# Performance work log

Measured on AMD Instinct MI355X. Metric: run time of the kernel, lower is better.

## Reference

```python
import math
import jax, jax.numpy as jnp
from jax import lax

D_MODEL = 2048
BATCH = 4
SEQ = 4096
DEPTH = 2

GRID_W = 64
CTX_LEN = 256
ATTN_WIDTH = D_MODEL // 2
DA_HEAD_DIM = 128
DA_HEADS = ATTN_WIDTH // (2 * DA_HEAD_DIM)
SSM_WIDTH = D_MODEL // 4
SSM_GROUP = 16
SSM_GROUPS = SSM_WIDTH // SSM_GROUP
SSM_STATE = 64
FOURIER_WIDTH = D_MODEL - ATTN_WIDTH - SSM_WIDTH
FOURIER_HEADS = 4
FOURIER_GROUP = FOURIER_WIDTH // FOURIER_HEADS
MIX_WIDTH = ATTN_WIDTH + SSM_WIDTH + FOURIER_WIDTH
IN_WIDTH = 3 * ATTN_WIDTH + SSM_WIDTH + FOURIER_WIDTH
D_FF = -(-8 * D_MODEL // (3 * 256)) * 256
N_MOD = 6
Q_BLOCK = 128
ROPE_BASE = 10000.0
ROPE_PAIRS = DA_HEAD_DIM // 4
NORM_EPS = 1e-6
SUBLN_EPS = 1e-5
DT_MIN = 1e-3
DT_MAX = 1e-1
C_SCALE = 0.5


def rmsnorm(x, g, eps=NORM_EPS):
    xf = x.astype(jnp.float32)
    y = xf * lax.rsqrt(jnp.mean(xf * xf, axis=-1, keepdims=True) + eps)
    return (y * g.astype(jnp.float32)).astype(x.dtype)


def rope_tables(n_tokens):
    rows = n_tokens // GRID_W
    r = jnp.broadcast_to(jnp.arange(rows, dtype=jnp.float32)[:, None], (rows, GRID_W)).reshape(-1)
    col = jnp.broadcast_to(jnp.arange(GRID_W, dtype=jnp.float32)[None, :], (rows, GRID_W)).reshape(-1)
    inv = ROPE_BASE ** (-jnp.arange(ROPE_PAIRS, dtype=jnp.float32) / ROPE_PAIRS)
    ang = jnp.stack([r[:, None] * inv, col[:, None] * inv], axis=1)
    return jnp.cos(ang), jnp.sin(ang)


def apply_rope2d(x, cos, sin):
    b, t, h, m, d = x.shape
    xf = x.astype(jnp.float32).reshape(b, t, h, m, 2, 2, ROPE_PAIRS)
    x1, x2 = xf[..., 0, :], xf[..., 1, :]
    cs = cos[None, :, None, None]
    sn = sin[None, :, None, None]
    out = jnp.stack([x1 * cs - x2 * sn, x2 * cs + x1 * sn], axis=-2)
    return out.reshape(b, t, h, m, d).astype(x.dtype)


def diff_attend(q, k, v, lam):
    s = jnp.einsum('bqhcd,bkhcd->bhcqk', q, k).astype(jnp.float32) * (DA_HEAD_DIM ** -0.5)
    p = jax.nn.softmax(s, axis=-1)
    a = p[:, :, 0] - lam * p[:, :, 1]
    return jnp.einsum('bhqk,bkhe->bqhe', a.astype(v.dtype), v)


def diff_attention(q, k, v, qc, kc, vc, lam_q1, lam_k1, lam_q2, lam_k2, g_subln, lam_init, cos, sin, need_ctx):
    f32 = jnp.float32
    b, t = q.shape[:2]
    lam = (jnp.exp(jnp.sum(lam_q1.astype(f32) * lam_k1.astype(f32)))
           - jnp.exp(jnp.sum(lam_q2.astype(f32) * lam_k2.astype(f32))) + lam_init)
    q = apply_rope2d(q, cos, sin)
    k = apply_rope2d(k, cos, sin)
    k_all = jnp.concatenate([kc, k], axis=1)
    v_all = jnp.concatenate([vc, v], axis=1)
    nq = t // Q_BLOCK
    qb = q.reshape(b, nq, Q_BLOCK, DA_HEADS, 2, DA_HEAD_DIM).swapaxes(0, 1)
    o = lax.map(lambda blk: diff_attend(blk, k_all, v_all, lam), qb)
    o = o.swapaxes(0, 1).reshape(b, t, DA_HEADS, 2 * DA_HEAD_DIM)

    def finish(o_):
        return (rmsnorm(o_, g_subln, SUBLN_EPS) * (1.0 - lam_init)).reshape(o_.shape[0], o_.shape[1], ATTN_WIDTH)

    out = finish(o)
    out_c = finish(diff_attend(qc, kc, vc, lam)) if need_ctx else None
    return out, out_c


def _scan_combine(left, right):
    a1, b1 = left
    a2, b2 = right
    return a1 * a2, a2 * b1 + b2


def linear_recurrence(a_bar, bu, reverse):
    a_full = jnp.broadcast_to(a_bar, bu.shape)
    return lax.associative_scan(_scan_combine, (a_full, bu), reverse=reverse, axis=1)[1]


def s5_bidirectional(u, uc, a_re, a_im, log_dt, b_re, b_im, c_re, c_im, d_skip, w_glu, b_glu, need_ctx):
    f32 = jnp.float32
    bsz, t = u.shape[:2]
    ug = u.astype(f32).reshape(bsz, t, SSM_GROUPS, SSM_GROUP)
    ucg = uc.astype(f32).reshape(bsz, uc.shape[1], SSM_GROUPS, SSM_GROUP)
    dsk = d_skip.astype(f32).reshape(SSM_GROUPS, SSM_GROUP)
    y = dsk * ug
    yc = dsk * ucg if need_ctx else None
    u_cplx = ug.astype(jnp.complex64)
    uc_cplx = ucg.astype(jnp.complex64)
    for direction in range(2):
        rev = direction == 1
        lam_a = lax.complex(a_re[direction].astype(f32), a_im[direction].astype(f32))
        dt = jnp.exp(log_dt[direction].astype(f32))[:, None]
        a_bar = jnp.exp(lam_a * dt)
        b_bar = ((a_bar - 1.0) / lam_a)[:, :, None] * lax.complex(b_re[direction].astype(f32), b_im[direction].astype(f32))
        c_mat = lax.complex(c_re[direction].astype(f32), c_im[direction].astype(f32))
        h_ctx = linear_recurrence(a_bar, jnp.einsum('btgh,gph->btgp', uc_cplx, b_bar), rev)
        h0 = h_ctx[:, 0] if rev else h_ctx[:, -1]
        bu = jnp.einsum('btgh,gph->btgp', u_cplx, b_bar)
        edge = -1 if rev else 0
        bu = bu.at[:, edge].add(a_bar * h0)
        h = linear_recurrence(a_bar, bu, rev)
        y = y + jnp.real(jnp.einsum('btgp,ghp->btgh', h, c_mat))
        if need_ctx:
            yc = yc + jnp.real(jnp.einsum('btgp,ghp->btgh', h_ctx, c_mat))

    def glu(yy):
        g = jax.nn.gelu(yy.reshape(yy.shape[0], yy.shape[1], SSM_WIDTH))
        return g * jax.nn.sigmoid(g @ w_glu.astype(f32) + b_glu.astype(f32))

    out = glu(y).astype(u.dtype)
    out_c = glu(yc).astype(uc.dtype) if need_ctx else None
    return out, out_c


def fourier_mix(u, w_four, b_four):
    bsz, t = u.shape[:2]
    ug = u.astype(jnp.float32).reshape(bsz, t, FOURIER_HEADS, FOURIER_GROUP)
    mixed = jnp.real(jnp.fft.fft2(ug, axes=(1, 3), norm='ortho')).astype(u.dtype)
    out = jnp.einsum('btgc,gcd->btgd', mixed, w_four) + b_four
    return out.reshape(bsz, t, FOURIER_WIDTH)


def split_in(z):
    b, t = z.shape[:2]
    q = z[..., :ATTN_WIDTH].reshape(b, t, DA_HEADS, 2, DA_HEAD_DIM)
    k = z[..., ATTN_WIDTH:2 * ATTN_WIDTH].reshape(b, t, DA_HEADS, 2, DA_HEAD_DIM)
    v = z[..., 2 * ATTN_WIDTH:3 * ATTN_WIDTH].reshape(b, t, DA_HEADS, 2 * DA_HEAD_DIM)
    u_ssm = z[..., 3 * ATTN_WIDTH:3 * ATTN_WIDTH + SSM_WIDTH]
    u_four = z[..., 3 * ATTN_WIDTH + SSM_WIDTH:]
    return q, k, v, u_ssm, u_four


def swiglu(h, w_gate, w_up, w_down):
    return (jax.nn.silu(h @ w_gate) * (h @ w_up)) @ w_down


def setup_inputs(seed: int = 0) -> dict:
    key = jax.random.key(seed)
    ks = jax.random.split(key, 32)
    f32 = jnp.float32
    L, D, G, P, H = DEPTH, D_MODEL, SSM_GROUPS, SSM_STATE, SSM_GROUP

    def nrm(k, shape, scale):
        return jax.random.normal(k, shape, f32) * scale

    n_idx = jnp.arange(P, dtype=f32)
    return {
        'x': nrm(ks[0], (BATCH, SEQ, D), 1.0),
        'c': nrm(ks[1], (BATCH, D), 1.0),
        'ctx': nrm(ks[2], (BATCH, CTX_LEN, D), 1.0),
        'c_ctx': nrm(ks[3], (D,), 1.0),
        'w_mod': nrm(ks[4], (L, D, N_MOD * D), D ** -0.5),
        'b_mod': nrm(ks[5], (L, N_MOD * D), 0.01),
        'g_mix_pre': 1.0 + nrm(ks[6], (L, D), 0.02),
        'g_mix_post': 1.0 + nrm(ks[7], (L, D), 0.02),
        'g_ffn_pre': 1.0 + nrm(ks[8], (L, D), 0.02),
        'g_ffn_post': 1.0 + nrm(ks[9], (L, D), 0.02),
        'w_in': nrm(ks[10], (L, D, IN_WIDTH), D ** -0.5),
        'w_out': nrm(ks[11], (L, MIX_WIDTH, D), MIX_WIDTH ** -0.5),
        'lam_q1': nrm(ks[12], (L, DA_HEAD_DIM), 0.1),
        'lam_k1': nrm(ks[13], (L, DA_HEAD_DIM), 0.1),
        'lam_q2': nrm(ks[14], (L, DA_HEAD_DIM), 0.1),
        'lam_k2': nrm(ks[15], (L, DA_HEAD_DIM), 0.1),
        'g_subln': 1.0 + nrm(ks[16], (L, 2 * DA_HEAD_DIM), 0.02),
        'ssm_a_re': -0.5 + nrm(ks[17], (L, 2, G, P), 0.01),
        'ssm_a_im': math.pi * n_idx + nrm(ks[18], (L, 2, G, P), 0.01),
        'ssm_log_dt': jax.random.uniform(ks[19], (L, 2, G), f32, minval=math.log(DT_MIN), maxval=math.log(DT_MAX)),
        'ssm_b_re': nrm(ks[20], (L, 2, G, P, H), (2 * H) ** -0.5),
        'ssm_b_im': nrm(ks[21], (L, 2, G, P, H), (2 * H) ** -0.5),
        'ssm_c_re': nrm(ks[22], (L, 2, G, H, P), C_SCALE),
        'ssm_c_im': nrm(ks[23], (L, 2, G, H, P), C_SCALE),
        'ssm_d': nrm(ks[24], (L, SSM_WIDTH), 1.0),
        'w_glu': nrm(ks[25], (L, SSM_WIDTH, SSM_WIDTH), SSM_WIDTH ** -0.5),
        'b_glu': nrm(ks[26], (L, SSM_WIDTH), 0.01),
        'w_four': nrm(ks[27], (L, FOURIER_HEADS, FOURIER_GROUP, FOURIER_GROUP), FOURIER_GROUP ** -0.5),
        'b_four': nrm(ks[28], (L, FOURIER_HEADS, FOURIER_GROUP), 0.01),
        'w_gate': nrm(ks[29], (L, D, D_FF), D ** -0.5),
        'w_up': nrm(ks[30], (L, D, D_FF), D ** -0.5),
        'w_down': nrm(ks[31], (L, D_FF, D), D_FF ** -0.5),
    }


def reference(x, c, ctx, c_ctx, w_mod, b_mod, g_mix_pre, g_mix_post, g_ffn_pre, g_ffn_post, w_in, w_out,
              lam_q1, lam_k1, lam_q2, lam_k2, g_subln, ssm_a_re, ssm_a_im, ssm_log_dt, ssm_b_re, ssm_b_im,
              ssm_c_re, ssm_c_im, ssm_d, w_glu, b_glu, w_four, b_four, w_gate, w_up, w_down):
    n_tok = x.shape[1]
    cos, sin = rope_tables(n_tok)
    xl, xc = x, ctx
    for l in range(DEPTH):
        need_ctx = l < DEPTH - 1
        lam_init = 0.8 - 0.6 * math.exp(-0.3 * l)
        m = (jax.nn.silu(c) @ w_mod[l] + b_mod[l]).reshape(c.shape[0], 1, N_MOD, D_MODEL)
        mc = (jax.nn.silu(c_ctx) @ w_mod[l] + b_mod[l]).reshape(1, 1, N_MOD, D_MODEL)

        h = rmsnorm(xl, g_mix_pre[l]) * (1.0 + m[:, :, 1]) + m[:, :, 0]
        hc = rmsnorm(xc, g_mix_pre[l]) * (1.0 + mc[:, :, 1]) + mc[:, :, 0]
        q, k, v, u_ssm, u_four = split_in(h @ w_in[l])
        qc, kc, vc, uc_ssm, uc_four = split_in(hc @ w_in[l])
        att, att_c = diff_attention(q, k, v, qc, kc, vc, lam_q1[l], lam_k1[l], lam_q2[l], lam_k2[l],
                                    g_subln[l], lam_init, cos, sin, need_ctx)
        ssm, ssm_c = s5_bidirectional(u_ssm, uc_ssm, ssm_a_re[l], ssm_a_im[l], ssm_log_dt[l], ssm_b_re[l],
                                      ssm_b_im[l], ssm_c_re[l], ssm_c_im[l], ssm_d[l], w_glu[l], b_glu[l], need_ctx)
        four = fourier_mix(u_four, w_four[l], b_four[l])
        mix = jnp.concatenate([att, ssm, four], axis=-1) @ w_out[l]
        xl = xl + m[:, :, 2] * rmsnorm(mix, g_mix_post[l])

        f = swiglu(rmsnorm(xl, g_ffn_pre[l]) * (1.0 + m[:, :, 4]) + m[:, :, 3], w_gate[l], w_up[l], w_down[l])
        xl = xl + m[:, :, 5] * rmsnorm(f, g_ffn_post[l])

        if need_ctx:
            four_c = fourier_mix(uc_four, w_four[l], b_four[l])
            mix_c = jnp.concatenate([att_c, ssm_c, four_c], axis=-1) @ w_out[l]
            xc = xc + mc[:, :, 2] * rmsnorm(mix_c, g_mix_post[l])
            fc = swiglu(rmsnorm(xc, g_ffn_pre[l]) * (1.0 + mc[:, :, 4]) + mc[:, :, 3], w_gate[l], w_up[l], w_down[l])
            xc = xc + mc[:, :, 5] * rmsnorm(fc, g_ffn_post[l])
    return xl
```

## Files before the change

kernel.hip:

```cpp
#include <hip/hip_runtime.h>
#include <hip/hip_cooperative_groups.h>
#include <cstdio>
#include <cstdint>
namespace cg = cooperative_groups;

typedef unsigned short bf16_t;
using bf16x8 = __attribute__((ext_vector_type(8))) short;
using s16x4  = __attribute__((ext_vector_type(4))) short;
using f32x4  = __attribute__((ext_vector_type(4))) float;
using f32x16 = __attribute__((ext_vector_type(16))) float;
using u32x4  = __attribute__((ext_vector_type(4))) unsigned;
using u32x2  = __attribute__((ext_vector_type(2))) unsigned;
#define LAS __attribute__((address_space(3)))

constexpr int NB = 4, SEQ = 4096, CTXL = 256, TPB = SEQ + CTXL  , TT = NB * TPB  ;
constexpr int DM = 2048, NIN = 4608, DFF = 5632, NMODC = 6 * DM  ;
constexpr int NTHREADS = 512, SHM_BYTES = 131072;

constexpr size_t al256(size_t x) { return (x + 255) / 256 * 256; }
constexpr size_t OFF_X    = 0;
constexpr size_t OFF_WIN  = OFF_X + (size_t)TT * DM * 4;
constexpr size_t OFF_WOUT = OFF_WIN + (size_t)NIN * DM * 2;
constexpr size_t OFF_WGU  = OFF_WOUT + (size_t)DM * DM * 2;
constexpr size_t OFF_WD   = OFF_WGU + (size_t)2 * DFF * DM * 2;
// ... 441 lines not shown
      for (int j = 0; j < 8; ++j) { const float ph = (float)((k * (t0 + j)) & 4095) * (1.f / 4096.f); v[j] = (part ? __builtin_amdgcn_sinf(ph) : __builtin_amdgcn_cosf(ph)) * (1.f / 64.f); }
      u32x4 w = {cvtpk(v[0], v[1]), cvtpk(v[2], v[3]), cvtpk(v[4], v[5]), cvtpk(v[6], v[7])}; *(u32x4*)(DL + i * 8) = w; }
    bf16_t* DC = (bf16_t*)(p.ws + OFF_DFTC);
    for (long i = c.gtid; i < 2L * 256 * 32; i += c.nthr) { const int part = (int)(i >> 13), k = (int)((i >> 5) & 255), t0 = (int)(i & 31) * 8; float v[8];
#pragma unroll
      for (int j = 0; j < 8; ++j) { const float ph = (float)((k * (t0 + j)) & 255) * (1.f / 256.f); v[j] = (part ? __builtin_amdgcn_sinf(ph) : __builtin_amdgcn_cosf(ph)) * (1.f / 16.f); }
      u32x4 w = {cvtpk(v[0], v[1]), cvtpk(v[2], v[3]), cvtpk(v[4], v[5]), cvtpk(v[6], v[7])}; *(u32x4*)(DC + i * 8) = w; }
  }
  {
    float* W = (float*)(p.ws + OFF_WCS);
    for (long i = c.gtid; i < 2L * 2 * 4 * 128 * 128; i += c.nthr) { const int d = (int)(i & 127), cc = (int)((i >> 7) & 127), g = (int)((i >> 14) & 3), cs = (int)((i >> 16) & 1), l = (int)(i >> 17);
      const float* wf = p.w_four + ((size_t)(l * 4 + g) * 128) * 128 + d; float a = 0.f;
      for (int j = 0; j < 128; ++j) { const float ph = (float)((j * cc) & 127) * (1.f / 128.f); a += (cs ? __builtin_amdgcn_sinf(ph) : __builtin_amdgcn_cosf(ph)) * wf[(size_t)j * 128]; }
      W[i] = a * 0.08838834764831845f; }
  }
}

__device__ __forceinline__ void reduce_mod(const Params& p, const Ctx& c) {
  const float* MP = (const float*)(p.ws + OFF_MP); float* MOD = (float*)(p.ws + OFF_MOD);
  for (long o = c.gtid; o < 5L * 24576; o += c.nthr) { const int v = (int)(o / 24576), gc = (int)(o % 24576), l = gc / NMODC, col = gc % NMODC;
    float a = p.b_mod[gc];
#pragma unroll
    for (int ks = 0; ks < 16; ++ks) a += MP[((size_t)ks * 5 + v) * 24576 + gc];
    MOD[(size_t)(l * 5 + v) * NMODC + col] = a; }
}

__device__ __forceinline__ void prenorm_row(const f32x4 (&x)[8], float rinv, const float* g, const float* sc, const float* sh, bf16_t* dst, int lane) {
#pragma unroll
  for (int i = 0; i < 8; ++i) { const int col = (lane + 64 * i) * 4; const f32x4 gg = *(const f32x4*)(g + col), s1 = *(const f32x4*)(sc + col), s0 = *(const f32x4*)(sh + col);
    const f32x4 y = (x[i] * rinv * gg) * (s1 + 1.f) + s0; u32x2 o = {cvtpk(y[0], y[1]), cvtpk(y[2], y[3])}; *(u32x2*)(dst + col) = o; }
}
__device__ __forceinline__ float sumsq8(const f32x4 (&x)[8]) { float s = 0.f;
#pragma unroll
  for (int i = 0; i < 8; ++i) s += x[i][0] * x[i][0] + x[i][1] * x[i][1] + x[i][2] * x[i][2] + x[i][3] * x[i][3];
  return wave_sum(s); }

__device__ __forceinline__ const float* xrow_src(const Params& p, int l, int b, int t, int row) {
  if (l != 0) return (const float*)(p.ws + OFF_X) + (size_t)row * DM;
  const float* base = t < CTXL ? p.ctx : p.x; const size_t off = t < CTXL ? ((size_t)b * CTXL + t) * DM : ((size_t)b * SEQ + (t - CTXL)) * DM; return base + off;
}
__device__ __forceinline__ void phase_prenorm(const Params& p, const Ctx& c, int l) {
  bf16_t* Hn = (bf16_t*)(p.ws + OFF_HN);
  for (int row = c.gwave; row < TT; row += c.nwave) { const int b = row / TPB, t = row % TPB, v = t < CTXL ? 4 : b;
    f32x4 x[8]; const f32x4* xr = (const f32x4*)xrow_src(p, l, b, t, row);
#pragma unroll
    for (int i = 0; i < 8; ++i) x[i] = xr[c.lane + 64 * i];
    const float rinv = rsqrtf(sumsq8(x) * (1.f / DM) + 1e-6f);
    prenorm_row(x, rinv, p.g_mix_pre + (size_t)l * DM, modp(p, l, v, 1), modp(p, l, v, 0), Hn + (size_t)row * DM, c.lane); }
}
__device__ __forceinline__ void phase_postmix(const Params& p, const Ctx& c, int l, bool last) {
  float* X = (float*)(p.ws + OFF_X); const bf16_t* MIX = (const bf16_t*)(p.ws + OFF_Z1); bf16_t* Hn = (bf16_t*)(p.ws + OFF_HN);
  for (int row = c.gwave; row < TT; row += c.nwave) { const int b = row / TPB, t = row % TPB, v = t < CTXL ? 4 : b; if (last && t < CTXL) continue;
    f32x4 m[8], x[8]; const u32x2* mr = (const u32x2*)(MIX + (size_t)row * DM); f32x4* xr = (f32x4*)(X + (size_t)row * DM); const f32x4* xs = (const f32x4*)xrow_src(p, l, b, t, row);
#pragma unroll
    for (int i = 0; i < 8; ++i) { const u32x2 w = mr[c.lane + 64 * i]; m[i] = (f32x4){__uint_as_float(w[0] << 16), __uint_as_float(w[0] & 0xffff0000u), __uint_as_float(w[1] << 16), __uint_as_float(w[1] & 0xffff0000u)}; x[i] = xs[c.lane + 64 * i]; }
    const float r1 = rsqrtf(sumsq8(m) * (1.f / DM) + 1e-6f); const float* gp = p.g_mix_post + (size_t)l * DM; const float* m2 = modp(p, l, v, 2);
#pragma unroll
    for (int i = 0; i < 8; ++i) { const int col = (c.lane + 64 * i) * 4; x[i] += *(const f32x4*)(m2 + col) * (m[i] * r1 * *(const f32x4*)(gp + col)); xr[c.lane + 64 * i] = x[i]; }
    const float r2 = rsqrtf(sumsq8(x) * (1.f / DM) + 1e-6f);
    prenorm_row(x, r2, p.g_ffn_pre + (size_t)l * DM, modp(p, l, v, 4), modp(p, l, v, 3), Hn + (size_t)row * DM, c.lane); }
}
__device__ __forceinline__ void phase_postffn(const Params& p, const Ctx& c, int l, bool last) {
  float* X = (float*)(p.ws + OFF_X); const bf16_t* F = (const bf16_t*)(p.ws + OFF_Z1); bf16_t* Hn = (bf16_t*)(p.ws + OFF_HN);
  for (int row = c.gwave; row < TT; row += c.nwave) { const int b = row / TPB, t = row % TPB, v = t < CTXL ? 4 : b; if (last && t < CTXL) continue;
    f32x4 m[8], x[8]; const u32x2* mr = (const u32x2*)(F + (size_t)row * DM); f32x4* xr = (f32x4*)(X + (size_t)row * DM);
#pragma unroll
    for (int i = 0; i < 8; ++i) { const u32x2 w = mr[c.lane + 64 * i]; m[i] = (f32x4){__uint_as_float(w[0] << 16), __uint_as_float(w[0] & 0xffff0000u), __uint_as_float(w[1] << 16), __uint_as_float(w[1] & 0xffff0000u)}; x[i] = xr[c.lane + 64 * i]; }
    const float r1 = rsqrtf(sumsq8(m) * (1.f / DM) + 1e-6f); const float* gp = p.g_ffn_post + (size_t)l * DM; const float* m5 = modp(p, l, v, 5);
#pragma unroll
    for (int i = 0; i < 8; ++i) { const int col = (c.lane + 64 * i) * 4; x[i] += *(const f32x4*)(m5 + col) * (m[i] * r1 * *(const f32x4*)(gp + col)); }
    if (last) { f32x4* o = (f32x4*)(p.out + ((size_t)b * SEQ + (t - CTXL)) * DM);
#pragma unroll
      for (int i = 0; i < 8; ++i) o[c.lane + 64 * i] = x[i]; }
    else {
#pragma unroll
      for (int i = 0; i < 8; ++i) xr[c.lane + 64 * i] = x[i];
      const float r2 = rsqrtf(sumsq8(x) * (1.f / DM) + 1e-6f);
      prenorm_row(x, r2, p.g_mix_pre + (size_t)(l + 1) * DM, modp(p, l + 1, v, 1), modp(p, l + 1, v, 0), Hn + (size_t)row * DM, c.lane); } }
}

typedef f32x4 Acc[2][2][4][2];
__device__ __forceinline__ int lat_pm(int i) { return (i >> 4) * 17 + 1 + (i & 15); }

struct SchedMN {
  const char* A; const char* B; size_t strA, strB;
  int nM, nN, pn0, latonly, nextra, blk, nblk;
  __device__ __forceinline__ bool next(int i, gm::Unit& u) const {
    const int it = i * nblk + blk, nmain = nM * nN;
    if (it < nmain) { gm::tile_of(it, nM, nN, u.pm, u.pn); if (latonly) u.pm = lat_pm(u.pm); u.pn += pn0; return true; }
    if (it < nmain + nextra) { const int j = it - nmain; u.pm = (j / 10) * 17; u.pn = 4 + (j % 10); return true; }
    return false;
  }
  __device__ __forceinline__ const char* pA(const gm::Unit& u) const { return A + (size_t)u.pm * strA; }
  __device__ __forceinline__ const char* pB(const gm::Unit& u) const { return B + (size_t)u.pn * strB; }
};

struct EpiIn {
  bf16_t *Qb, *Kb, *Vb, *UG; const float *rc, *rs;
  __device__ __forceinline__ void operator()(const Acc& acc, const gm::Unit& u, int wr, int wc, int fr, int fq) const {
    const int pm = u.pm, pn = u.pn; const bool isctx = (pm % 17) == 0; const int brow = pm * 256;
#pragma unroll
    for (int ai = 0; ai < 2; ++ai)
#pragma unroll
      for (int m = 0; m < 4; ++m) { const int row = brow + ai * 128 + wr * 64 + m * 16 + fr;
        if (pn < 8) { bf16_t* dst = Qb + (size_t)(pn >> 2) * TT * 1024 + (size_t)row * 1024 + (pn & 3) * 256 + wc * 32 + fq * 4;
          f32x4 cs = {1.f, 1.f, 1.f, 1.f}, sn = {0.f, 0.f, 0.f, 0.f};
          if (!isctx) { const int tl = (row % TPB) - CTXL; const int pos = (wc >> 1) ? (tl & 63) : (tl >> 6); const int p0 = (wc & 1) * 16 + fq * 4;
            cs = *(const f32x4*)(rc + pos * 32 + p0); sn = *(const f32x4*)(rs + pos * 32 + p0); }
#pragma unroll
          for (int bj = 0; bj < 2; ++bj) { const f32x4 v1 = acc[ai][bj][m][0], v2 = acc[ai][bj][m][1]; const f32x4 o1 = v1 * cs - v2 * sn, o2 = v2 * cs + v1 * sn;
            u32x2 w1 = {cvtpk(o1[0], o1[1]), cvtpk(o1[2], o1[3])}, w2 = {cvtpk(o2[0], o2[1]), cvtpk(o2[2], o2[3])};
            *(u32x2*)(dst + bj * 128) = w1; *(u32x2*)(dst + bj * 128 + 16) = w2; } }
        else if (pn < 12) { bf16_t* dst = Vb + (size_t)row * 1024 + (pn - 8) * 256 + wc * 32 + fq * 4;
#pragma unroll
          for (int bj = 0; bj < 2; ++bj)
#pragma unroll
            for (int n = 0; n < 2; ++n) { const f32x4 v = acc[ai][bj][m][n]; u32x2 w = {cvtpk(v[0], v[1]), cvtpk(v[2], v[3])}; *(u32x2*)(dst + bj * 128 + n * 16) = w; } }
        else { const int b = row / TPB, t = row % TPB; bf16_t* dst = UG + ((size_t)(b * 136 + (t >> 5))) * 768 + (t & 31) * 16 + ((fq * 4) & 15);
#pragma unroll
          for (int bj = 0; bj < 2; ++bj)
#pragma unroll
            for (int n = 0; n < 2; ++n) { const int g = ((pn - 12) * 256 + bj * 128 + wc * 32 + n * 16 + fq * 4) >> 4; const f32x4 v = acc[ai][bj][m][n];
              u32x2 w = {cvtpk(v[0], v[1]), cvtpk(v[2], v[3])}; *(u32x2*)(dst + (size_t)g * 768 * 768) = w; } } }
  }
};
struct EpiPQ {
  bf16_t *PT;
  __device__ __forceinline__ void operator()(const Acc& acc, const gm::Unit& u, int wr, int wc, int fr, int fq) const {
    const int pm = u.pm, pn = u.pn, b = pm / 17, tt = pm % 17, part = (pn - 14) >> 1; const size_t cb = (size_t)(part * NB + b) * 512 + (pn & 1) * 256;
    const size_t ld = tt == 0 ? 256 : 4096; bf16_t* dstm = PT + (tt == 0 ? (size_t)2 * NB * 512 * 4096 + cb * 256 : cb * 4096 + (size_t)(tt - 1) * 256);
#pragma unroll
    for (int ai = 0; ai < 2; ++ai)
#pragma unroll
      for (int bj = 0; bj < 2; ++bj)
#pragma unroll
        for (int m = 0; m < 4; ++m)
#pragma unroll
          for (int n = 0; n < 2; ++n) { const f32x4 v = acc[ai][bj][m][n]; u32x2 w = {cvtpk(v[0], v[1]), cvtpk(v[2], v[3])};
            *(u32x2*)(dstm + (size_t)(bj * 128 + wc * 32 + n * 16 + fr) * ld + ai * 128 + wr * 64 + m * 16 + fq * 4) = w; }
  }
};
__device__ __forceinline__ void phase_gemm_in(const Params& p, const Ctx& c, int l, LAS unsigned char* lds) {
  SchedMN S; S.A = p.ws + OFF_HN; S.B = p.ws + OFF_WIN; S.strA = (size_t)256 * DM * 2; S.strB = (size_t)256 * DM * 2; S.blk = c.blk; S.nblk = c.nblk;
  S.nM = l == 0 ? 68 : 64; S.latonly = l == 0 ? 0 : 1;
  { S.nN = 14; S.pn0 = 0; S.nextra = l == 0 ? 0 : 40;
    EpiIn E; E.Qb = (bf16_t*)(p.ws + OFF_Z1 + Z1_Q); E.Kb = (bf16_t*)(p.ws + OFF_Z1 + Z1_K); E.Vb = (bf16_t*)(p.ws + OFF_Z1 + Z1_V); E.UG = (bf16_t*)(p.ws + OFF_Z2 + Z2_UG);
    E.rc = (const float*)(p.ws + OFF_ROPE); E.rs = E.rc + 64 * 32;
    gm::gemm_phase<true>(lds, DM, DM, DM, S, E); }
  { S.nN = 4; S.pn0 = 14; S.nextra = 0;
    EpiPQ E; E.PT = (bf16_t*)(p.ws + OFF_Z2 + Z2_CAT);
    gm::gemm_phase<false>(lds, DM, DM, DM, S, E); }
}

template <int LAT> struct SchedFour {
  const bf16_t *DM_, *PT; int blk, nblk;
  __device__ __forceinline__ bool next(int i, gm::Unit& u) const { const int it = i * nblk + blk; if (it >= (LAT ? 256 : 16)) return false; u.pm = it; u.pn = 0; return true; }
  __device__ __forceinline__ const char* pA(const gm::Unit& u) const { const int it = u.pm;
    if (LAT) { const int kt = it & 15, part = (it >> 5) & 1; return (const char*)(DM_ + ((size_t)part * 4096 + kt * 256) * 4096); }
    const int part = (it >> 1) & 1; return (const char*)(DM_ + (size_t)part * 256 * 256); }
  __device__ __forceinline__ const char* pB(const gm::Unit& u) const { const int it = u.pm;
    if (LAT) { const int nt_ = (it >> 4) & 1, part = (it >> 5) & 1, b = it >> 6; return (const char*)(PT + ((size_t)(part * NB + b) * 512 + nt_ * 256) * 4096); }
    const int nt_ = it & 1, part = (it >> 1) & 1, b = it >> 2; return (const char*)(PT + (size_t)2 * NB * 512 * 4096 + ((size_t)(part * NB + b) * 512 + nt_ * 256) * 256); }
};
template <int LAT> struct EpiFour {
  float *FC, *FS;
  __device__ __forceinline__ void operator()(const Acc& acc, const gm::Unit& u, int wr, int wc, int fr, int fq) const { const int it = u.pm; int kt, nt_, part, b, toff;
    if (LAT) { kt = it & 15; nt_ = (it >> 4) & 1; part = (it >> 5) & 1; b = it >> 6; toff = CTXL; } else { kt = 0; nt_ = it & 1; part = (it >> 1) & 1; b = it >> 2; toff = 0; }
    float* dst = FC + (size_t)part * TT * 512 + ((size_t)b * TPB + toff + kt * 256) * 512 + nt_ * 256 + wc * 32 + fq * 4;
#pragma unroll
    for (int ai = 0; ai < 2; ++ai)
#pragma unroll
      for (int m = 0; m < 4; ++m) { float* dr = dst + (size_t)(ai * 128 + wr * 64 + m * 16 + fr) * 512;
#pragma unroll
        for (int bj = 0; bj < 2; ++bj)
#pragma unroll
          for (int n = 0; n < 2; ++n) *(f32x4*)(dr + bj * 128 + n * 16) = acc[ai][bj][m][n]; }
  }
};
__device__ __forceinline__ void phase_fourier(const Params& p, const Ctx& c, int l, LAS unsigned char* lds) {
  const bf16_t* PT = (const bf16_t*)(p.ws + OFF_Z2 + Z2_CAT);
  float* FC = (float*)(p.ws + OFF_Z2 + Z2_FC); float* FS = (float*)(p.ws + OFF_Z2 + Z2_FS);
  { const SchedFour<1> S{(const bf16_t*)(p.ws + OFF_DFTL), PT, c.blk, c.nblk}; const EpiFour<1> E{FC, FS}; gm::gemm_phase<true>(lds, 4096, 4096, 4096, S, E); }
  if (l == 0) { const SchedFour<0> S{(const bf16_t*)(p.ws + OFF_DFTC), PT, c.blk, c.nblk}; const EpiFour<0> E{FC, FS}; gm::gemm_phase<true>(lds, 256, 256, 256, S, E); }
}

struct SchedSsmS { const char *UG, *EM; int blk, nblk;
  __device__ __forceinline__ bool next(int i, gm::Unit& u) const { const int it = i * nblk + blk; if (it >= 96) return false; u.pm = it; u.pn = 0; return true; }
  __device__ __forceinline__ const char* pA(const gm::Unit& u) const { const int g = u.pm / 3, pm = u.pm % 3; return UG + ((size_t)g * 768 + pm * 256) * 768 * 2; }
  __device__ __forceinline__ const char* pB(const gm::Unit& u) const { const int g = u.pm / 3; return EM + (size_t)g * 256 * 512 * 2; } };
struct EpiSsmS { float* SB;
  __device__ __forceinline__ void operator()(const Acc& acc, const gm::Unit& u, int wr, int wc, int fr, int fq) const { const int g = u.pm / 3, pm = u.pm % 3;
#pragma unroll
    for (int ai = 0; ai < 2; ++ai)
#pragma unroll
      for (int m = 0; m < 4; ++m) { const int r = pm * 256 + ai * 128 + wr * 64 + m * 16 + fr; if (r >= 544) continue; float* dr = SB + ((size_t)g * 768 + r) * 256 + wc * 32 + fq * 4;
#pragma unroll
        for (int bj = 0; bj < 2; ++bj)
#pragma unroll
          for (int n = 0; n < 2; ++n) *(f32x4*)(dr + bj * 128 + n * 16) = acc[ai][bj][m][n]; }
  } };
__device__ __forceinline__ void phase_ssm_states(const Params& p, const Ctx& c, LAS unsigned char* lds) {
  const SchedSsmS S{p.ws + OFF_Z2 + Z2_UG, p.ws + OFF_EM, c.blk, c.nblk}; const EpiSsmS E{(float*)(p.ws + OFF_Z2 + Z2_SB)};
  gm::gemm_phase<true>(lds, 768, 512, 512, S, E);
}
// ... 7 lines not shown
    for (int ai = 0; ai < 2; ++ai)
#pragma unroll
      for (int m = 0; m < 4; ++m) { const int r = pm * 256 + ai * 128 + wr * 64 + m * 16 + fr; if (r >= 544) continue; const int b = r / 136, ch = r % 136; if (last && ch < 8) continue;
        bf16_t* dr = Gg + ((size_t)b * TPB + ch * 32) * 512 + g * 16 + ((fq * 4) & 15);
#pragma unroll
        for (int bj = 0; bj < 2; ++bj)
#pragma unroll
          for (int n = 0; n < 2; ++n) { const int t = (u.pn * 256 + bj * 128 + wc * 32 + n * 16 + fq * 4) >> 4; const f32x4 y = acc[ai][bj][m][n];
            u32x2 w = {cvtpk(gelu_tanh(y[0]), gelu_tanh(y[1])), cvtpk(gelu_tanh(y[2]), gelu_tanh(y[3]))}; *(u32x2*)(dr + (size_t)t * 512) = w; } }
  } };
__device__ __forceinline__ void phase_ssm_y(const Params& p, const Ctx& c, bool last, LAS unsigned char* lds) {
  const SchedSsmY S{p.ws + OFF_Z2 + Z2_UG, p.ws + OFF_TF, c.blk, c.nblk}; const EpiSsmY E{(bf16_t*)(p.ws + OFF_Z2 + Z2_GG), last ? 1 : 0};
  gm::gemm_phase<true>(lds, 768, 768, 768, S, E);
}

struct EpiGlu {
  const bf16_t* Gg; bf16_t* Cat; const float* bg;
  __device__ __forceinline__ void operator()(const Acc& acc, const gm::Unit& u, int wr, int wc, int fr, int fq) const { const int pm = u.pm, pn = u.pn;
#pragma unroll
    for (int ai = 0; ai < 2; ++ai)
#pragma unroll
      for (int m = 0; m < 4; ++m) { const int row = pm * 256 + ai * 128 + wr * 64 + m * 16 + fr;
#pragma unroll
        for (int bj = 0; bj < 2; ++bj)
#pragma unroll
          for (int n = 0; n < 2; ++n) { const int col = pn * 256 + bj * 128 + wc * 32 + n * 16 + fq * 4; const f32x4 z = acc[ai][bj][m][n] + *(const f32x4*)(bg + col);
            const u32x2 gw = *(const u32x2*)(Gg + (size_t)row * 512 + col);
            const float g0 = __uint_as_float(gw[0] << 16), g1 = __uint_as_float(gw[0] & 0xffff0000u), g2 = __uint_as_float(gw[1] << 16), g3 = __uint_as_float(gw[1] & 0xffff0000u);
            u32x2 w = {cvtpk(g0 * sigmoidf_(z[0]), g1 * sigmoidf_(z[1])), cvtpk(g2 * sigmoidf_(z[2]), g3 * sigmoidf_(z[3]))};
            *(u32x2*)(Cat + (size_t)row * DM + 1024 + col) = w; } }
  }
};
__device__ __forceinline__ void phase_glu(const Params& p, const Ctx& c, int l, bool last, LAS unsigned char* lds) {
  SchedMN S; S.A = p.ws + OFF_Z2 + Z2_GG; S.B = p.ws + OFF_WGLU; S.strA = (size_t)256 * 512 * 2; S.strB = (size_t)256 * 512 * 2; S.blk = c.blk; S.nblk = c.nblk;
  S.nM = last ? 64 : 68; S.latonly = last ? 1 : 0; S.nN = 2; S.pn0 = 0; S.nextra = 0;
  EpiGlu E; E.Gg = (const bf16_t*)(p.ws + OFF_Z2 + Z2_GG); E.Cat = (bf16_t*)(p.ws + OFF_Z2 + Z2_CAT); E.bg = p.b_glu + (size_t)l * 512;
  gm::gemm_phase<true>(lds, 512, 512, 512, S, E);
}

struct EpiF32 {
  bf16_t* O;
  __device__ __forceinline__ void operator()(const Acc& acc, const gm::Unit& u, int wr, int wc, int fr, int fq) const {
    bf16_t* dst = O + (size_t)u.pm * 256 * DM + u.pn * 256 + wc * 32 + fq * 4;
#pragma unroll
    for (int ai = 0; ai < 2; ++ai)
#pragma unroll
      for (int m = 0; m < 4; ++m) { bf16_t* dr = dst + (size_t)(ai * 128 + wr * 64 + m * 16 + fr) * DM;
#pragma unroll
        for (int bj = 0; bj < 2; ++bj)
#pragma unroll
          for (int n = 0; n < 2; ++n) { const f32x4 v = acc[ai][bj][m][n]; u32x2 w = {cvtpk(v[0], v[1]), cvtpk(v[2], v[3])}; *(u32x2*)(dr + bj * 128 + n * 16) = w; } }
  }
};
template <int KK>
__device__ __forceinline__ void phase_gemm_f32out(const Params& p, const Ctx& c, bool last, const char* A, const char* W, LAS unsigned char* lds) {
  SchedMN S; S.A = A; S.B = W; S.strA = (size_t)256 * KK * 2; S.strB = (size_t)256 * KK * 2; S.blk = c.blk; S.nblk = c.nblk;
  S.nM = last ? 64 : 68; S.latonly = last ? 1 : 0; S.nN = 8; S.pn0 = 0; S.nextra = 0;
  EpiF32 E; E.O = (bf16_t*)(p.ws + OFF_Z1);
  gm::gemm_phase<true>(lds, KK, KK, KK, S, E);
}

struct EpiGU {
  bf16_t* ACT;
  __device__ __forceinline__ void operator()(const Acc& acc, const gm::Unit& u, int wr, int wc, int fr, int fq) const {
    bf16_t* dst = ACT + (size_t)u.pm * 256 * DFF + u.pn * 128 + wc * 32 + fq * 4;
#pragma unroll
    for (int ai = 0; ai < 2; ++ai)
#pragma unroll
      for (int m = 0; m < 4; ++m) { bf16_t* dr = dst + (size_t)(ai * 128 + wr * 64 + m * 16 + fr) * DFF;
#pragma unroll
        for (int n = 0; n < 2; ++n) { const f32x4 g = acc[ai][0][m][n], uu = acc[ai][1][m][n];
          u32x2 w = {cvtpk(g[0] * sigmoidf_(g[0]) * uu[0], g[1] * sigmoidf_(g[1]) * uu[1]), cvtpk(g[2] * sigmoidf_(g[2]) * uu[2], g[3] * sigmoidf_(g[3]) * uu[3])};
          *(u32x2*)(dr + n * 16) = w; } }
  }
};
__device__ __forceinline__ void phase_gemm_gu(const Params& p, const Ctx& c, bool last, LAS unsigned char* lds) {
  SchedMN S; S.A = p.ws + OFF_HN; S.B = p.ws + OFF_WGU; S.strA = (size_t)256 * DM * 2; S.strB = (size_t)256 * DM * 2; S.blk = c.blk; S.nblk = c.nblk;
  S.nM = last ? 64 : 68; S.latonly = last ? 1 : 0; S.nN = 44; S.pn0 = 0; S.nextra = 0;
  EpiGU E; E.ACT = (bf16_t*)(p.ws + OFF_Z2);
  gm::gemm_phase<true>(lds, DM, DM, DM, S, E);
}

__device__ __forceinline__ void phase_attn(const Params& p, const Ctx& c, int l, char* lds) {
  const bf16_t* Qb = (const bf16_t*)(p.ws + OFF_Z1 + Z1_Q); const bf16_t* Kb = (const bf16_t*)(p.ws + OFF_Z1 + Z1_K); const bf16_t* Vb = (const bf16_t*)(p.ws + OFF_Z1 + Z1_V);
  bf16_t* O = (bf16_t*)(p.ws + OFF_HN);
  const int ntot = (l == 0) ? 1024 + 64 : 1024;
  for (int v = c.blk; v < ntot; v += c.nblk) {
    int combo, qb, seq;
    if (v < 1024) { const int rd = v >> 8, w = v & 255; combo = rd * 16 + (w & 7) * 2 + ((w >> 3) >> 4); qb = 1 + ((w >> 3) & 15); seq = TPB; }
    else { combo = v - 1024; qb = 0; seq = CTXL; }
    const int e = combo & 1, mp = (combo >> 1) & 1, h = (combo >> 2) & 3, b = combo >> 4;
    const size_t r0 = (size_t)b * TPB;
    at::body(Qb + (r0 + qb * 256) * 1024 + (h * 2 + mp) * 128, Kb + r0 * 1024 + (h * 2 + mp) * 128, Vb + r0 * 1024 + h * 256 + e * 128,
             O + (r0 + qb * 256) * DM + (h * 2 + mp) * 256 + e * 128, seq, lds);
  }
}

__device__ __forceinline__ void phase_combine(const Params& p, const Ctx& c, int l, bool last) {
  const bf16_t* O = (const bf16_t*)(p.ws + OFF_HN); bf16_t* Cat = (bf16_t*)(p.ws + OFF_Z2 + Z2_CAT);
  const float* FC = (const float*)(p.ws + OFF_Z2 + Z2_FC); const float* FS = (const float*)(p.ws + OFF_Z2 + Z2_FS);
  const float lam_init = 0.8f - 0.6f * expf(-0.3f * (float)l);
  float lam;
  { const float a1 = p.lam_q1[l * 128 + c.lane] * p.lam_k1[l * 128 + c.lane] + p.lam_q1[l * 128 + 64 + c.lane] * p.lam_k1[l * 128 + 64 + c.lane];
    const float a2 = p.lam_q2[l * 128 + c.lane] * p.lam_k2[l * 128 + c.lane] + p.lam_q2[l * 128 + 64 + c.lane] * p.lam_k2[l * 128 + 64 + c.lane];
    lam = expf(wave_sum(a1)) - expf(wave_sum(a2)) + lam_init; }
  const f32x4 gs = *(const f32x4*)(p.g_subln + (size_t)l * 256 + c.lane * 4);
  for (int row = c.gwave; row < TT; row += c.nwave) { const int t = row % TPB; if (last && t < CTXL) continue;
    const bf16_t* orow = O + (size_t)row * DM; bf16_t* crow_ = Cat + (size_t)row * DM;
#pragma unroll
    for (int h = 0; h < 4; ++h) { const u32x2 a = *(const u32x2*)(orow + (h * 2) * 256 + c.lane * 4), bq = *(const u32x2*)(orow + (h * 2 + 1) * 256 + c.lane * 4);
      f32x4 o; o[0] = __uint_as_float(a[0] << 16) - lam * __uint_as_float(bq[0] << 16); o[1] = __uint_as_float(a[0] & 0xffff0000u) - lam * __uint_as_float(bq[0] & 0xffff0000u);
      o[2] = __uint_as_float(a[1] << 16) - lam * __uint_as_float(bq[1] << 16); o[3] = __uint_as_float(a[1] & 0xffff0000u) - lam * __uint_as_float(bq[1] & 0xffff0000u);
// ... 64 lines not shown
      __builtin_amdgcn_fence(__ATOMIC_ACQUIRE, "agent");
      asm volatile("s_waitcnt vmcnt(0)" ::: "memory");
    }
  }
  __syncthreads();
}

__global__ void __launch_bounds__(NTHREADS) mega(Params p_arg) {
  extern __shared__ __attribute__((aligned(16))) char shm[];
  __shared__ uint4 xb_words;
  cg::grid_group grid = cg::this_grid();
  typedef const __attribute__((address_space(4))) Params* KP;
  KP kp = (KP)__builtin_amdgcn_kernarg_segment_ptr();
  unsigned* bar = (unsigned*)(p_arg.ws + OFF_BAR);
  if (threadIdx.x == 0) xb_words = make_uint4(0u, 0u, 0u, 0u);
  if (blockIdx.x == 0) for (int i = threadIdx.x; i < XCD_BAR_WORDS; i += NTHREADS) bar[i] = 0u;
  __syncthreads();
  Ctx c;
#define RECTX() do { asm volatile("" : "+s"(kp)); int t_ = threadIdx.x; asm volatile("" : "+v"(t_)); int b_ = blockIdx.x; asm volatile("" : "+s"(b_)); \
    c.tid = t_; c.wid = t_ >> 6; c.lane = t_ & 63; c.blk = b_; c.nblk = gridDim.x; c.gwave = c.blk * 8 + c.wid; c.nwave = c.nblk * 8; \
    c.gtid = (long)c.blk * NTHREADS + c.tid; c.nthr = (long)c.nblk * NTHREADS; } while (0)
  RECTX();
  LAS unsigned char* gshm = (LAS unsigned char*)shm; float* fl = (float*)shm;

#define PP (*(const Params*)kp)
#define GSYNC() do { RECTX(); XcdBarrier xb_; xb_.bar = (unsigned*)(kp->ws + OFF_BAR); xb_.x = xb_xcc_id(); xb_.st = (volatile LAS unsigned*)&xb_words; xcd_barrier(xb_); } while (0)
  phase0a(PP, c, fl);
  RECTX(); ssm_tables(PP, c);
  RECTX(); convert_weights(PP, c, 0, fl);
  grid.sync();
  RECTX(); if (threadIdx.x == 0) (void)xb_add((unsigned*)(kp->ws + OFF_BAR) + XB_XCNT(xb_xcc_id()), 1u);
  RECTX(); reduce_mod(PP, c);
  RECTX(); fold_four(PP, c, 0, fl);
  RECTX(); ssm_build_mef(PP, c, 0);
  GSYNC();
  RECTX(); ssm_build_t(PP, c, 0);
  RECTX(); phase_prenorm(PP, c, 0);
  GSYNC();
  for (int l = 0; l < 2; ++l) {
    const bool last = (l == 1);
    RECTX(); phase_gemm_in(PP, c, l, gshm);
    GSYNC();
    RECTX(); phase_fourier(PP, c, l, gshm);
    RECTX(); phase_ssm_states(PP, c, gshm);
    GSYNC();
    RECTX(); ssm_carry(PP, c, l);
    RECTX(); phase_attn(PP, c, l, shm);
    GSYNC();
    RECTX(); phase_ssm_y(PP, c, last, gshm);
    RECTX(); phase_combine(PP, c, l, last);
    GSYNC();
    RECTX(); phase_glu(PP, c, l, last, gshm);
    GSYNC();
    RECTX(); phase_gemm_f32out<DM>(PP, c, last, kp->ws + OFF_Z2 + Z2_CAT, kp->ws + OFF_WOUT, gshm);
    GSYNC();
    if (!last) { RECTX(); ssm_build_mef(PP, c, 1); }
    RECTX(); phase_postmix(PP, c, l, last);
    GSYNC();
    RECTX(); phase_gemm_gu(PP, c, last, gshm);
    GSYNC();
    RECTX(); phase_gemm_f32out<DFF>(PP, c, last, kp->ws + OFF_Z2, kp->ws + OFF_WD, gshm);
    GSYNC();
    if (!last) { RECTX(); ssm_build_t(PP, c, 1); }
    RECTX(); phase_postffn(PP, c, l, last);
    if (!last) { RECTX(); convert_weights(PP, c, 1, fl); RECTX(); fold_four(PP, c, 1, fl); GSYNC(); }
  }
}

extern "C" void kernel_launch(void* const* d_in, const int* in_sizes, int n_in, void* d_out, int out_size, void* d_ws, size_t ws_size,
                              hipStream_t stream) {
  static int grid_blocks = 0;
  if (!grid_blocks) {
    (void)hipFuncSetAttribute((const void*)mega, hipFuncAttributeMaxDynamicSharedMemorySize, SHM_BYTES);
    int dev = 0, cus = 0, per_cu = 0;
    (void)hipGetDevice(&dev);
    (void)hipDeviceGetAttribute(&cus, hipDeviceAttributeMultiprocessorCount, dev);
    (void)hipOccupancyMaxActiveBlocksPerMultiprocessor(&per_cu, mega, NTHREADS, SHM_BYTES);
    if (per_cu < 1) per_cu = 1;
    grid_blocks = cus;
  }
  if (n_in != 32 || ws_size < WS_NEED) { fprintf(stderr, "kernel_launch: bad n_in %d or ws %zu < %zu\n", n_in, ws_size, WS_NEED); return; }
  Params p{};
  const float** f = (const float**)&p;
  for (int i = 0; i < 32; ++i) f[i] = (const float*)d_in[i];
  p.out = (float*)d_out; p.ws = (char*)d_ws;
  void* args[] = {&p};
  hipError_t e = hipLaunchCooperativeKernel((void*)mega, dim3(grid_blocks), dim3(NTHREADS), args, SHM_BYTES, stream);
  if (e != hipSuccess) fprintf(stderr, "cooperative launch failed: %s (grid %d)\n", hipGetErrorString(e), grid_blocks);
}
```

Baseline: 5.864 ms.

## Split-K context-row GEMM tiles and fuse PQ GEMM into input projection

The output-projection and down-projection GEMMs now run only latent tiles in the main pass. The context-row tiles go through a separate split-K pass: 8 or 11 K-slices write bf16 partial slabs, and the post-norm phases sum those slabs. This is meant to shorten the tail where a few long context tiles leave most workgroups idle. The separate PQ GEMM pass in the input projection is folded into one wider N schedule, with a scalar transposed-store epilogue. The cost is extra slab traffic, bf16 rounding of the partial sums, scattered 2-byte stores, and reuse of workspace regions as slabs.

```diff
diff --git a/kernel.hip b/kernel.hip
--- a/kernel.hip
+++ b/kernel.hip
@@ -517,8 +517,15 @@
   float* X = (float*)(p.ws + OFF_X); const bf16_t* MIX = (const bf16_t*)(p.ws + OFF_Z1); bf16_t* Hn = (bf16_t*)(p.ws + OFF_HN);
   for (int row = c.gwave; row < TT; row += c.nwave) { const int b = row / TPB, t = row % TPB, v = t < CTXL ? 4 : b; if (last && t < CTXL) continue;
     f32x4 m[8], x[8]; const u32x2* mr = (const u32x2*)(MIX + (size_t)row * DM); f32x4* xr = (f32x4*)(X + (size_t)row * DM); const f32x4* xs = (const f32x4*)xrow_src(p, l, b, t, row);
-#pragma unroll
-    for (int i = 0; i < 8; ++i) { const u32x2 w = mr[c.lane + 64 * i]; m[i] = (f32x4){__uint_as_float(w[0] << 16), __uint_as_float(w[0] & 0xffff0000u), __uint_as_float(w[1] << 16), __uint_as_float(w[1] & 0xffff0000u)}; x[i] = xs[c.lane + 64 * i]; }
+    if (t < CTXL) { const u32x2* sl = (const u32x2*)(p.ws + OFF_Z2) + ((size_t)b * CTXL + t) * (DM / 4);
+#pragma unroll
+      for (int i = 0; i < 8; ++i) { m[i] = (f32x4){0.f, 0.f, 0.f, 0.f}; x[i] = xs[c.lane + 64 * i]; }
+      for (int s = 0; s < 8; ++s) {
+#pragma unroll
+        for (int i = 0; i < 8; ++i) { const u32x2 w = sl[(size_t)s * NB * CTXL * (DM / 4) + c.lane + 64 * i]; m[i] += (f32x4){__uint_as_float(w[0] << 16), __uint_as_float(w[0] & 0xffff0000u), __uint_as_float(w[1] << 16), __uint_as_float(w[1] & 0xffff0000u)}; } } }
+    else {
+#pragma unroll
+    for (int i = 0; i < 8; ++i) { const u32x2 w = mr[c.lane + 64 * i]; m[i] = (f32x4){__uint_as_float(w[0] << 16), __uint_as_float(w[0] & 0xffff0000u), __uint_as_float(w[1] << 16), __uint_as_float(w[1] & 0xffff0000u)}; x[i] = xs[c.lane + 64 * i]; } }
     const float r1 = rsqrtf(sumsq8(m) * (1.f / DM) + 1e-6f); const float* gp = p.g_mix_post + (size_t)l * DM; const float* m2 = modp(p, l, v, 2);
 #pragma unroll
     for (int i = 0; i < 8; ++i) { const int col = (c.lane + 64 * i) * 4; x[i] += *(const f32x4*)(m2 + col) * (m[i] * r1 * *(const f32x4*)(gp + col)); xr[c.lane + 64 * i] = x[i]; }
@@ -526,11 +533,18 @@
     prenorm_row(x, r2, p.g_ffn_pre + (size_t)l * DM, modp(p, l, v, 4), modp(p, l, v, 3), Hn + (size_t)row * DM, c.lane); }
 }
 __device__ __forceinline__ void phase_postffn(const Params& p, const Ctx& c, int l, bool last) {
-  float* X = (float*)(p.ws + OFF_X); const bf16_t* F = (const bf16_t*)(p.ws + OFF_Z1); bf16_t* Hn = (bf16_t*)(p.ws + OFF_HN);
+  float* X = (float*)(p.ws + OFF_X); const bf16_t* F = (const bf16_t*)(p.ws + OFF_Z1 + (size_t)TT * DM * 2); bf16_t* Hn = (bf16_t*)(p.ws + OFF_HN);
   for (int row = c.gwave; row < TT; row += c.nwave) { const int b = row / TPB, t = row % TPB, v = t < CTXL ? 4 : b; if (last && t < CTXL) continue;
     f32x4 m[8], x[8]; const u32x2* mr = (const u32x2*)(F + (size_t)row * DM); f32x4* xr = (f32x4*)(X + (size_t)row * DM);
-#pragma unroll
-    for (int i = 0; i < 8; ++i) { const u32x2 w = mr[c.lane + 64 * i]; m[i] = (f32x4){__uint_as_float(w[0] << 16), __uint_as_float(w[0] & 0xffff0000u), __uint_as_float(w[1] << 16), __uint_as_float(w[1] & 0xffff0000u)}; x[i] = xr[c.lane + 64 * i]; }
+    if (t < CTXL) { const u32x2* sl = (const u32x2*)(p.ws + OFF_Z1) + ((size_t)b * CTXL + t) * (DM / 4);
+#pragma unroll
+      for (int i = 0; i < 8; ++i) { m[i] = (f32x4){0.f, 0.f, 0.f, 0.f}; x[i] = xr[c.lane + 64 * i]; }
+      for (int s = 0; s < 11; ++s) {
+#pragma unroll
+        for (int i = 0; i < 8; ++i) { const u32x2 w = sl[(size_t)s * NB * CTXL * (DM / 4) + c.lane + 64 * i]; m[i] += (f32x4){__uint_as_float(w[0] << 16), __uint_as_float(w[0] & 0xffff0000u), __uint_as_float(w[1] << 16), __uint_as_float(w[1] & 0xffff0000u)}; } } }
+    else {
+#pragma unroll
+    for (int i = 0; i < 8; ++i) { const u32x2 w = mr[c.lane + 64 * i]; m[i] = (f32x4){__uint_as_float(w[0] << 16), __uint_as_float(w[0] & 0xffff0000u), __uint_as_float(w[1] << 16), __uint_as_float(w[1] & 0xffff0000u)}; x[i] = xr[c.lane + 64 * i]; } }
     const float r1 = rsqrtf(sumsq8(m) * (1.f / DM) + 1e-6f); const float* gp = p.g_ffn_post + (size_t)l * DM; const float* m5 = modp(p, l, v, 5);
 #pragma unroll
     for (int i = 0; i < 8; ++i) { const int col = (c.lane + 64 * i) * 4; x[i] += *(const f32x4*)(m5 + col) * (m[i] * r1 * *(const f32x4*)(gp + col)); }
@@ -561,7 +575,7 @@
 };
 
 struct EpiIn {
-  bf16_t *Qb, *Kb, *Vb, *UG; const float *rc, *rs;
+  bf16_t *Qb, *Kb, *Vb, *UG, *PT; const float *rc, *rs;
   __device__ __forceinline__ void operator()(const Acc& acc, const gm::Unit& u, int wr, int wc, int fr, int fq) const {
     const int pm = u.pm, pn = u.pn; const bool isctx = (pm % 17) == 0; const int brow = pm * 256;
 #pragma unroll
@@ -581,40 +595,29 @@
           for (int bj = 0; bj < 2; ++bj)
 #pragma unroll
             for (int n = 0; n < 2; ++n) { const f32x4 v = acc[ai][bj][m][n]; u32x2 w = {cvtpk(v[0], v[1]), cvtpk(v[2], v[3])}; *(u32x2*)(dst + bj * 128 + n * 16) = w; } }
-        else { const int b = row / TPB, t = row % TPB; bf16_t* dst = UG + ((size_t)(b * 136 + (t >> 5))) * 768 + (t & 31) * 16 + ((fq * 4) & 15);
+        else if (pn < 14) { const int b = row / TPB, t = row % TPB; bf16_t* dst = UG + ((size_t)(b * 136 + (t >> 5))) * 768 + (t & 31) * 16 + ((fq * 4) & 15);
 #pragma unroll
           for (int bj = 0; bj < 2; ++bj)
 #pragma unroll
             for (int n = 0; n < 2; ++n) { const int g = ((pn - 12) * 256 + bj * 128 + wc * 32 + n * 16 + fq * 4) >> 4; const f32x4 v = acc[ai][bj][m][n];
-              u32x2 w = {cvtpk(v[0], v[1]), cvtpk(v[2], v[3])}; *(u32x2*)(dst + (size_t)g * 768 * 768) = w; } } }
-  }
-};
-struct EpiPQ {
-  bf16_t *PT;
-  __device__ __forceinline__ void operator()(const Acc& acc, const gm::Unit& u, int wr, int wc, int fr, int fq) const {
-    const int pm = u.pm, pn = u.pn, b = pm / 17, tt = pm % 17, part = (pn - 14) >> 1; const size_t cb = (size_t)(part * NB + b) * 512 + (pn & 1) * 256;
-    const size_t ld = tt == 0 ? 256 : 4096; bf16_t* dstm = PT + (tt == 0 ? (size_t)2 * NB * 512 * 4096 + cb * 256 : cb * 4096 + (size_t)(tt - 1) * 256);
-#pragma unroll
-    for (int ai = 0; ai < 2; ++ai)
-#pragma unroll
-      for (int bj = 0; bj < 2; ++bj)
-#pragma unroll
-        for (int m = 0; m < 4; ++m)
-#pragma unroll
-          for (int n = 0; n < 2; ++n) { const f32x4 v = acc[ai][bj][m][n]; u32x2 w = {cvtpk(v[0], v[1]), cvtpk(v[2], v[3])};
-            *(u32x2*)(dstm + (size_t)(bj * 128 + wc * 32 + n * 16 + fr) * ld + ai * 128 + wr * 64 + m * 16 + fq * 4) = w; }
+              u32x2 w = {cvtpk(v[0], v[1]), cvtpk(v[2], v[3])}; *(u32x2*)(dst + (size_t)g * 768 * 768) = w; } }
+        else {
+          const int b = pm / 17, tt = pm % 17, part = (pn - 14) >> 1; const size_t cb = (size_t)(part * NB + b) * 512 + (pn & 1) * 256; const size_t ld = tt == 0 ? 256 : 4096;
+          bf16_t* dstm = PT + (tt == 0 ? (size_t)2 * NB * 512 * 4096 + cb * 256 : cb * 4096 + (size_t)(tt - 1) * 256) + ai * 128 + wr * 64 + m * 16 + fr;
+#pragma unroll
+          for (int bj = 0; bj < 2; ++bj)
+#pragma unroll
+            for (int n = 0; n < 2; ++n) { const f32x4 v = acc[ai][bj][m][n]; const unsigned w0 = cvtpk(v[0], v[1]), w1 = cvtpk(v[2], v[3]); bf16_t* d = dstm + (size_t)(bj * 128 + wc * 32 + n * 16 + fq * 4) * ld;
+              d[0] = (bf16_t)(w0 & 0xffff); d[ld] = (bf16_t)(w0 >> 16); d[2 * ld] = (bf16_t)(w1 & 0xffff); d[3 * ld] = (bf16_t)(w1 >> 16); } } }
   }
 };
 __device__ __forceinline__ void phase_gemm_in(const Params& p, const Ctx& c, int l, LAS unsigned char* lds) {
   SchedMN S; S.A = p.ws + OFF_HN; S.B = p.ws + OFF_WIN; S.strA = (size_t)256 * DM * 2; S.strB = (size_t)256 * DM * 2; S.blk = c.blk; S.nblk = c.nblk;
   S.nM = l == 0 ? 68 : 64; S.latonly = l == 0 ? 0 : 1;
-  { S.nN = 14; S.pn0 = 0; S.nextra = l == 0 ? 0 : 40;
-    EpiIn E; E.Qb = (bf16_t*)(p.ws + OFF_Z1 + Z1_Q); E.Kb = (bf16_t*)(p.ws + OFF_Z1 + Z1_K); E.Vb = (bf16_t*)(p.ws + OFF_Z1 + Z1_V); E.UG = (bf16_t*)(p.ws + OFF_Z2 + Z2_UG);
+  { S.nN = 18; S.pn0 = 0; S.nextra = l == 0 ? 0 : 40;
+    EpiIn E; E.PT = (bf16_t*)(p.ws + OFF_Z2 + Z2_CAT); E.Qb = (bf16_t*)(p.ws + OFF_Z1 + Z1_Q); E.Kb = (bf16_t*)(p.ws + OFF_Z1 + Z1_K); E.Vb = (bf16_t*)(p.ws + OFF_Z1 + Z1_V); E.UG = (bf16_t*)(p.ws + OFF_Z2 + Z2_UG);
     E.rc = (const float*)(p.ws + OFF_ROPE); E.rs = E.rc + 64 * 32;
     gm::gemm_phase<true>(lds, DM, DM, DM, S, E); }
-  { S.nN = 4; S.pn0 = 14; S.nextra = 0;
-    EpiPQ E; E.PT = (bf16_t*)(p.ws + OFF_Z2 + Z2_CAT);
-    gm::gemm_phase<false>(lds, DM, DM, DM, S, E); }
 }
 
 template <int LAT> struct SchedFour {
@@ -728,12 +731,30 @@
           for (int n = 0; n < 2; ++n) { const f32x4 v = acc[ai][bj][m][n]; u32x2 w = {cvtpk(v[0], v[1]), cvtpk(v[2], v[3])}; *(u32x2*)(dr + bj * 128 + n * 16) = w; } }
   }
 };
-template <int KK>
-__device__ __forceinline__ void phase_gemm_f32out(const Params& p, const Ctx& c, bool last, const char* A, const char* W, LAS unsigned char* lds) {
+struct SchedSplit { const char *A, *B; size_t strA, strB, kbytes; int nunits, blk, nblk;
+  __device__ __forceinline__ bool next(int i, gm::Unit& u) const { const int it = i * nblk + blk; if (it >= nunits) return false; u.pm = it; u.pn = 0; return true; }
+  __device__ __forceinline__ const char* pA(const gm::Unit& u) const { const int tile = u.pm & 31, sp = u.pm >> 5; return A + (size_t)((tile >> 3) * 17) * strA + sp * kbytes; }
+  __device__ __forceinline__ const char* pB(const gm::Unit& u) const { const int tile = u.pm & 31, sp = u.pm >> 5; return B + (size_t)(tile & 7) * strB + sp * kbytes; } };
+struct EpiAcc { bf16_t* SLAB;
+  __device__ __forceinline__ void operator()(const Acc& acc, const gm::Unit& u, int wr, int wc, int fr, int fq) const { const int tile = u.pm & 31, sp = u.pm >> 5;
+    bf16_t* dst = SLAB + ((size_t)sp * NB * CTXL + (tile >> 3) * 256) * DM + (tile & 7) * 256 + wc * 32 + fq * 4;
+#pragma unroll
+    for (int ai = 0; ai < 2; ++ai)
+#pragma unroll
+      for (int m = 0; m < 4; ++m) { bf16_t* dr = dst + (size_t)(ai * 128 + wr * 64 + m * 16 + fr) * DM;
+#pragma unroll
+        for (int bj = 0; bj < 2; ++bj)
+#pragma unroll
+          for (int n = 0; n < 2; ++n) { const f32x4 v = acc[ai][bj][m][n]; u32x2 w = {cvtpk(v[0], v[1]), cvtpk(v[2], v[3])}; *(u32x2*)(dr + bj * 128 + n * 16) = w; } }
+  } };
+template <int KK, int NSPLIT>
+__device__ __forceinline__ void phase_gemm_f32out(const Params& p, const Ctx& c, bool last, const char* A, const char* W, char* outp, char* slab, LAS unsigned char* lds) {
   SchedMN S; S.A = A; S.B = W; S.strA = (size_t)256 * KK * 2; S.strB = (size_t)256 * KK * 2; S.blk = c.blk; S.nblk = c.nblk;
-  S.nM = last ? 64 : 68; S.latonly = last ? 1 : 0; S.nN = 8; S.pn0 = 0; S.nextra = 0;
-  EpiF32 E; E.O = (bf16_t*)(p.ws + OFF_Z1);
+  S.nM = 64; S.latonly = 1; S.nN = 8; S.pn0 = 0; S.nextra = 0;
+  EpiF32 E; E.O = (bf16_t*)outp;
   gm::gemm_phase<true>(lds, KK, KK, KK, S, E);
+  if (!last) { const SchedSplit S2{A, W, (size_t)256 * KK * 2, (size_t)256 * KK * 2, (size_t)(KK / NSPLIT) * 2, 32 * NSPLIT, c.blk, c.nblk}; const EpiAcc E2{(bf16_t*)slab};
+    gm::gemm_phase<true>(lds, KK, KK, KK / NSPLIT, S2, E2); }
 }
 
 struct EpiGU {
@@ -904,14 +925,14 @@
     GSYNC();
     RECTX(); phase_glu(PP, c, l, last, gshm);
     GSYNC();
-    RECTX(); phase_gemm_f32out<DM>(PP, c, last, kp->ws + OFF_Z2 + Z2_CAT, kp->ws + OFF_WOUT, gshm);
+    RECTX(); phase_gemm_f32out<DM, 8>(PP, c, last, kp->ws + OFF_Z2 + Z2_CAT, kp->ws + OFF_WOUT, kp->ws + OFF_Z1, kp->ws + OFF_Z2, gshm);
     GSYNC();
     if (!last) { RECTX(); ssm_build_mef(PP, c, 1); }
     RECTX(); phase_postmix(PP, c, l, last);
     GSYNC();
     RECTX(); phase_gemm_gu(PP, c, last, gshm);
     GSYNC();
-    RECTX(); phase_gemm_f32out<DFF>(PP, c, last, kp->ws + OFF_Z2, kp->ws + OFF_WD, gshm);
+    RECTX(); phase_gemm_f32out<DFF, 11>(PP, c, last, kp->ws + OFF_Z2, kp->ws + OFF_WD, kp->ws + OFF_Z1 + (size_t)TT * DM * 2, kp->ws + OFF_Z1, gshm);
     GSYNC();
     if (!last) { RECTX(); ssm_build_t(PP, c, 1); }
     RECTX(); phase_postffn(PP, c, l, last);
```

Measured after the change: 5.835 ms. No clear change (-0.5%).
